# Optimization experiments

Hardware: AMD Instinct MI355X
Metric: run time of the kernel (lower is better)

## Reference

```python
"""Two-layer hybrid bidirectional encoder trunk.

Layer 0 (even): one combined input projection feeds three parallel head groups
  A: global grouped-query attention, per-head RMS-normalised q/k, 2-D axial rotary
     positions (row = t // GRID_W on the first half of each head, column = t % GRID_W
     on the second half), swept in 128-query blocks;
  B: +-128-token windowed grouped-query attention with a learned per-head sink logit
     and a shared T5 relative-position bias (32 log-spaced buckets), banded blocks;
  M: 4-head cross-attention into the memory tokens,
  plus a SiLU gate path; gate * concat(A, B, M) -> one output projection.
Layer 1 (odd): one combined input projection feeds
  C: 2-D neighbourhood attention (min(8, ROWS) x 16 clamped window on the token grid,
     key rows gathered per query grid row, learned per-head 2-D offset bias);
  M: 4-head memory cross-attention,
  plus a SiLU gate path; gate * concat(C, M) -> one output projection.
Pre-RMSNorm, plain residual adds, final RMSNorm.

Inputs: x (BATCH, SEQ, D_MODEL), mem (BATCH, 256, D_MODEL), parameters.
Output: (BATCH, SEQ, D_MODEL).
"""
import math
import jax, jax.numpy as jnp
from jax import lax
import numpy as np

D_MODEL = 1024
BATCH = 8
SEQ = 4096
DEPTH = 2

GRID_W = 64
HEAD_DIM = 64
BLOCK = 128
A_HEADS = 8
A_KV = 2
B_HEADS = 8
B_KV = 2
WINDOW = 128
C_HEADS = 16
NA_ROWS = 8
NA_COLS = 16
MEM_LEN = 256
M_HEADS = 4
M_HEAD_DIM = 128
MEM_W = M_HEADS * M_HEAD_DIM
REL_BUCKETS = 32
REL_MAX_DIST = 128
ROPE_THETA = 10000.0
EPS = 1e-6
MIX_EVEN = A_HEADS * HEAD_DIM + B_HEADS * HEAD_DIM + MEM_W
MIX_ODD = C_HEADS * HEAD_DIM + MEM_W
SPLIT_EVEN = [A_HEADS * HEAD_DIM, A_KV * HEAD_DIM, A_KV * HEAD_DIM,
              B_HEADS * HEAD_DIM, B_KV * HEAD_DIM, B_KV * HEAD_DIM,
              MEM_W, MIX_EVEN]
SPLIT_ODD = [C_HEADS * HEAD_DIM, C_HEADS * HEAD_DIM, C_HEADS * HEAD_DIM,
             MEM_W, MIX_ODD]
IN_EVEN = sum(SPLIT_EVEN)
IN_ODD = sum(SPLIT_ODD)
N_EVEN = (DEPTH + 1) // 2
N_ODD = DEPTH // 2


def rmsnorm(x, g):
    xf = x.astype(jnp.float32)
    y = xf * lax.rsqrt(jnp.mean(xf * xf, axis=-1, keepdims=True) + EPS)
    return (y * g.astype(jnp.float32)).astype(x.dtype)


def split_cols(z, sizes):
    offs = [int(v) for v in np.cumsum(sizes)[:-1]]
    return jnp.split(z, offs, axis=-1)


def _rotate_axis(xa, ang):
    x1, x2 = jnp.split(xa, 2, axis=-1)
    c = jnp.cos(ang)[None, :, None, :]
    s = jnp.sin(ang)[None, :, None, :]
    return jnp.concatenate([x1 * c - x2 * s, x1 * s + x2 * c], axis=-1)


def rope_2d(x, row, col):
    half = x.shape[-1] // 2
    nf = half // 2
    freqs = jnp.power(ROPE_THETA, -jnp.arange(nf, dtype=jnp.float32) / nf)
    xf = x.astype(jnp.float32)
    ang_r = row.astype(jnp.float32)[:, None] * freqs
    ang_c = col.astype(jnp.float32)[:, None] * freqs
    out = jnp.concatenate([_rotate_axis(xf[..., :half], ang_r),
                           _rotate_axis(xf[..., half:], ang_c)], axis=-1)
    return out.astype(x.dtype)


def t5_bucket(rel):
    nb = REL_BUCKETS // 2
    max_exact = nb // 2
    ret = jnp.where(rel > 0, nb, 0)
    n = jnp.abs(rel)
    nf = jnp.maximum(n, 1).astype(jnp.float32)
    large = max_exact + (jnp.log(nf / max_exact) / math.log(REL_MAX_DIST / max_exact)
                         * (nb - max_exact)).astype(jnp.int32)
    large = jnp.minimum(large, nb - 1)
    return ret + jnp.where(n < max_exact, n, large)


def global_gqa(q, k, v):
    B, S, Hq, dh = q.shape
    Hkv = k.shape[2]
    G = Hq // Hkv
    nb = S // BLOCK
    scale = dh ** -0.5
    qb = q.reshape(B, nb, BLOCK, Hkv, G, dh).transpose(1, 0, 2, 3, 4, 5)

    def one(qblk):
        s = jnp.einsum('bqkgd,bskd->bkgqs', qblk, k).astype(jnp.float32) * scale
        p = jax.nn.softmax(s, axis=-1).astype(v.dtype)
        return jnp.einsum('bkgqs,bskd->bqkgd', p, v)

    o = lax.map(one, qb)
    return o.transpose(1, 0, 2, 3, 4, 5).reshape(B, S, Hq * dh)


def window_gqa(q, k, v, sink, rel_bias):
    B, S, Hq, dh = q.shape
    Hkv = k.shape[2]
    G = Hq // Hkv
    nb = S // BLOCK
    span = BLOCK + 2 * WINDOW
    scale = dh ** -0.5
    kp = jnp.pad(k, ((0, 0), (WINDOW, WINDOW), (0, 0), (0, 0)))
    vp = jnp.pad(v, ((0, 0), (WINDOW, WINDOW), (0, 0), (0, 0)))
    qpos = jnp.arange(BLOCK)
    kpos = jnp.arange(span) - WINDOW
    rel = kpos[None, :] - qpos[:, None]
    band = jnp.abs(rel) <= WINDOW
    bias = rel_bias.astype(jnp.float32)[t5_bucket(rel)]
    bias = bias.transpose(2, 0, 1).reshape(Hkv, G, BLOCK, span)
    sk = sink.astype(jnp.float32).reshape(Hkv, G)[None, :, :, None, None]
    qb = q.reshape(B, nb, BLOCK, Hkv, G, dh).transpose(1, 0, 2, 3, 4, 5)

    def one(args):
        i, qblk = args
        start = i * BLOCK
        kb = lax.dynamic_slice_in_dim(kp, start, span, axis=1)
        vb = lax.dynamic_slice_in_dim(vp, start, span, axis=1)
        apos = start + kpos
        valid = band & (apos >= 0)[None, :] & (apos < S)[None, :]
        s = jnp.einsum('bqkgd,bskd->bkgqs', qblk, kb).astype(jnp.float32) * scale + bias
        s = jnp.where(valid, s, -jnp.inf)
        m = jnp.maximum(jnp.max(s, axis=-1, keepdims=True), sk)
        p = jnp.exp(s - m)
        denom = jnp.sum(p, axis=-1, keepdims=True) + jnp.exp(sk - m)
        return jnp.einsum('bkgqs,bskd->bqkgd', (p / denom).astype(v.dtype), vb)

    o = lax.map(one, (jnp.arange(nb), qb))
    return o.transpose(1, 0, 2, 3, 4, 5).reshape(B, S, Hq * dh)


def neighborhood_attn(q, k, v, rpb):
    B, S, H, dh = q.shape
    rows = S // GRID_W
    kr = min(NA_ROWS, rows)
    scale = dh ** -0.5
    qg = q.reshape(B, rows, GRID_W, H, dh)
    kg = k.reshape(B, rows, GRID_W, H, dh)
    vg = v.reshape(B, rows, GRID_W, H, dh)
    col = jnp.arange(GRID_W)
    cs = jnp.clip(col - NA_COLS // 2, 0, GRID_W - NA_COLS)
    colmask = (col[None, :] >= cs[:, None]) & (col[None, :] < cs[:, None] + NA_COLS)
    dc = jnp.clip(col[None, :] - col[:, None] + NA_COLS - 1, 0, 2 * NA_COLS - 2)
    rpb_cols = rpb.astype(jnp.float32)[:, :, dc]

    def one(r):
        rs = jnp.clip(r - kr // 2, 0, rows - kr)
        kblk = lax.dynamic_slice_in_dim(kg, rs, kr, axis=1)
        vblk = lax.dynamic_slice_in_dim(vg, rs, kr, axis=1)
        qblk = lax.dynamic_index_in_dim(qg, r, axis=1, keepdims=False)
        dr = rs + jnp.arange(kr) - r + NA_ROWS - 1
        bias = jnp.take(rpb_cols, dr, axis=1).transpose(0, 2, 1, 3)
        s = jnp.einsum('bqhd,bikhd->bhqik', qblk, kblk).astype(jnp.float32) * scale + bias
        s = jnp.where(colmask[:, None, :], s, -jnp.inf)
        p = jax.nn.softmax(s.reshape(B, H, GRID_W, kr * GRID_W), axis=-1)
        p = p.reshape(B, H, GRID_W, kr, GRID_W).astype(v.dtype)
        return jnp.einsum('bhqik,bikhd->bqhd', p, vblk)

    o = lax.map(one, jnp.arange(rows))
    return o.transpose(1, 0, 2, 3, 4).reshape(B, S, H * dh)


def memory_attn(q, mk, mv):
    B, S, Hm, dm = q.shape
    s = jnp.einsum('bshd,bmhd->bhsm', q, mk).astype(jnp.float32) * (dm ** -0.5)
    p = jax.nn.softmax(s, axis=-1).astype(mv.dtype)
    return jnp.einsum('bhsm,bmhd->bshd', p, mv).reshape(B, S, Hm * dm)


def setup_inputs(seed: int = 0) -> dict:
    key = jax.random.key(seed)
    ks = jax.random.split(key, 16)
    f32 = jnp.float32
    nrm = lambda k, shp: jax.random.normal(k, shp, dtype=f32)
    return {
        "x": nrm(ks[0], (BATCH, SEQ, D_MODEL)),
        "mem": nrm(ks[1], (BATCH, MEM_LEN, D_MODEL)),
        "norm_gain": 1.0 + 0.05 * nrm(ks[2], (DEPTH, D_MODEL)),
        "mem_norm_gain": 1.0 + 0.05 * nrm(ks[3], (D_MODEL,)),
        "w_in_even": nrm(ks[4], (N_EVEN, D_MODEL, IN_EVEN)) * D_MODEL ** -0.5,
        "w_out_even": nrm(ks[5], (N_EVEN, MIX_EVEN, D_MODEL)) * MIX_EVEN ** -0.5,
        "q_norm_a": 1.0 + 0.05 * nrm(ks[6], (N_EVEN, HEAD_DIM)),
        "k_norm_a": 1.0 + 0.05 * nrm(ks[7], (N_EVEN, HEAD_DIM)),
        "sink_b": 0.5 * nrm(ks[8], (N_EVEN, B_HEADS)),
        "rel_bias": 0.5 * nrm(ks[9], (REL_BUCKETS, B_HEADS)),
        "w_in_odd": nrm(ks[10], (N_ODD, D_MODEL, IN_ODD)) * D_MODEL ** -0.5,
        "w_out_odd": nrm(ks[11], (N_ODD, MIX_ODD, D_MODEL)) * MIX_ODD ** -0.5,
        "rpb_c": 0.5 * nrm(ks[12], (N_ODD, C_HEADS, 2 * NA_ROWS - 1, 2 * NA_COLS - 1)),
        "w_mem_kv": nrm(ks[13], (DEPTH, D_MODEL, 2 * MEM_W)) * D_MODEL ** -0.5,
        "final_norm_gain": 1.0 + 0.05 * nrm(ks[14], (D_MODEL,)),
    }


def reference(x, mem, norm_gain, mem_norm_gain, w_in_even, w_out_even, q_norm_a, k_norm_a,
              sink_b, rel_bias, w_in_odd, w_out_odd, rpb_c, w_mem_kv, final_norm_gain):
    B, S, _ = x.shape
    t = jnp.arange(S)
    grid_row = t // GRID_W
    grid_col = t % GRID_W
    memn = rmsnorm(mem, mem_norm_gain)
    Mlen = mem.shape[1]
    for l in range(DEPTH):
        h = rmsnorm(x, norm_gain[l])
        mk, mv = jnp.split(memn @ w_mem_kv[l], 2, axis=-1)
        mk = mk.reshape(B, Mlen, M_HEADS, M_HEAD_DIM)
        mv = mv.reshape(B, Mlen, M_HEADS, M_HEAD_DIM)
        if l % 2 == 0:
            e = l // 2
            qa, ka, va, qb, kb, vb, qm, gate = split_cols(h @ w_in_even[e], SPLIT_EVEN)
            qa = rope_2d(rmsnorm(qa.reshape(B, S, A_HEADS, HEAD_DIM), q_norm_a[e]), grid_row, grid_col)
            ka = rope_2d(rmsnorm(ka.reshape(B, S, A_KV, HEAD_DIM), k_norm_a[e]), grid_row, grid_col)
            ya = global_gqa(qa, ka, va.reshape(B, S, A_KV, HEAD_DIM))
            yb = window_gqa(qb.reshape(B, S, B_HEADS, HEAD_DIM),
                            kb.reshape(B, S, B_KV, HEAD_DIM),
                            vb.reshape(B, S, B_KV, HEAD_DIM), sink_b[e], rel_bias)
            ym = memory_attn(qm.reshape(B, S, M_HEADS, M_HEAD_DIM), mk, mv)
            y = jnp.concatenate([ya, yb, ym], axis=-1) * jax.nn.silu(gate)
            x = x + y @ w_out_even[e]
        else:
            o = l // 2
            qc, kc, vc, qm, gate = split_cols(h @ w_in_odd[o], SPLIT_ODD)
            yc = neighborhood_attn(qc.reshape(B, S, C_HEADS, HEAD_DIM),
                                   kc.reshape(B, S, C_HEADS, HEAD_DIM),
                                   vc.reshape(B, S, C_HEADS, HEAD_DIM), rpb_c[o])
            ym = memory_attn(qm.reshape(B, S, M_HEADS, M_HEAD_DIM), mk, mv)
            y = jnp.concatenate([yc, ym], axis=-1) * jax.nn.silu(gate)
            x = x + y @ w_out_odd[o]
    return rmsnorm(x, final_norm_gain)
```

## Files before the change

### kernel.hip

```cpp
#include <hip/hip_runtime.h>
#include <hip/hip_bf16.h>
#include <cstdio>
#include <cstdint>
#include <cmath>

#define LAS __attribute__((address_space(3)))
#define DEV __device__ __forceinline__
typedef unsigned short bf16_t;
typedef short bf16x8 __attribute__((ext_vector_type(8)));
typedef short s16x4 __attribute__((ext_vector_type(4)));
typedef float f32x4 __attribute__((ext_vector_type(4)));
typedef float f32x16 __attribute__((ext_vector_type(16)));
typedef unsigned u32x4 __attribute__((ext_vector_type(4)));
typedef unsigned u32x2 __attribute__((ext_vector_type(2)));

constexpr int NB = 8, SEQ = 4096, DM = 1024, MTOK = NB * SEQ, MEML = 256;
constexpr int IN0 = 3584, IN1 = 5120, MIX = 1536;
constexpr float EPSN = 1e-6f;
constexpr float LOG2E = 1.4426950408889634f;
constexpr float C2_64 = 0.125f * LOG2E;
constexpr float C2_128 = 0.08838834764831845f * LOG2E;
constexpr int Z0_QA = 0, Z0_KA = 512, Z0_VA = 640, Z0_QB = 768, Z0_KB = 1280, Z0_VB = 1408, Z0_QM = 1536, Z0_G = 2048;
constexpr int Z1_QC = 0, Z1_KC = 1024, Z1_VC = 2048, Z1_QM = 3072, Z1_G = 3584;

// ... 356 lines not shown
    for (int r = 0; r < 16; ++r) { const int orow = crow(r, hi); const float rli = 1.0f / wsf[32 + orow];
#pragma unroll
        for (int d0 = 0; d0 < NDB; ++d0) stg[orow * D + d0 * 32 + r32] = (bf16_t)f2bf(o[d0][r] * rli); }
    asm volatile("s_waitcnt lgkmcnt(0)" ::: "memory");
    constexpr int CPR = D / 8, NIT = (32 * CPR) / 64;
#pragma unroll
    for (int i = 0; i < NIT; ++i) { const int idx = i * 64 + lane, row = idx / CPR, ch = idx % CPR;
        const u32x4 ov = *(const LAS u32x4*)(stg + row * D + ch * 8);
        bf16_t* gp = Ow + (long)row * opitch + ch * 8;
        const u32x4 gv = *(const u32x4*)gp; u32x4 w;
#pragma unroll
        for (int q = 0; q < 4; ++q) w[q] = pk2(bflo(ov[q]) * bflo(gv[q]), bfhi(ov[q]) * bfhi(gv[q]));
        if (do_store) *(u32x4*)gp = w; }
    asm volatile("s_waitcnt lgkmcnt(0)\n\ts_barrier" ::: "memory");
}
#undef SBAR

struct FDense {
    static constexpr bool has_init = false;
    DEV long tile_row(int j) const { return 64L * j; }
    DEV bool active(int) const { return true; }
    DEV float init_m() const { return 0.f; }
    DEV void apply(f32x16&, f32x16&, int) const {}
};
struct FWindow {
    static constexpr bool has_init = true;
    int t_lo; int qpos0; float sink_l2; LAS const float* tab; int r32, hi;
    DEV long tile_row(int j) const { return t_lo + 64L * j; }
    DEV bool active(int) const { return true; }
    DEV float init_m() const { return sink_l2; }
    DEV void apply(f32x16& p0, f32x16& p1, int j) const {
        LAS const float* tp = tab + (t_lo + 64 * j - qpos0 - r32 + 191 + 4 * hi);
#pragma unroll
        for (int r = 0; r < 16; ++r) { const int o = (r & 3) + 8 * (r >> 2); p0[r] += tp[o]; p1[r] += tp[32 + o]; }
    }
};
struct FNeigh {
    static constexpr bool has_init = false;
    int kr_lo, rq, rs, cq, cs; LAS const float* rpbh; int hi;
    DEV long tile_row(int j) const { return 64L * (kr_lo + j); }
    DEV bool active(int j) const { const int kr = kr_lo + j; return kr >= rs && kr <= rs + 7; }
    DEV float init_m() const { return 0.f; }
    DEV void apply(f32x16& p0, f32x16& p1, int j) const {
        const int dr = kr_lo + j - rq + 7; LAS const float* tp = rpbh + dr * 32;
#pragma unroll
        for (int r = 0; r < 16; ++r) { const int kc = (r & 3) + 8 * (r >> 2) + 4 * hi;
            { const int dc = kc - cq + 15; const bool ok = (unsigned)(kc - cs) < 16u; const float b = tp[dc & 31]; p0[r] = ok ? p0[r] + b : NEG_INF; }
            { const int k2 = kc + 32; const int dc = k2 - cq + 15; const bool ok = (unsigned)(k2 - cs) < 16u; const float b = tp[dc & 31]; p1[r] = ok ? p1[r] + b : NEG_INF; } }
    }
};
}


#define GAS __attribute__((address_space(1)))
#define XB_TMO      128
#define XB_XCNT(j)  (256  + 64 * (j))
#define XB_XSUB(j)  (1280 + 64 * (j))
#define XB_XGEN(j)  (2304 + 64 * (j))
#define XB_TOP      3328
#define XB_TOPGEN   3392
#define XCD_BAR_WORDS 3456
#define XB_SPIN_CAP (1u << 18)
__device__ __forceinline__ unsigned xb_ld(unsigned* p)              { return __hip_atomic_load(p, __ATOMIC_RELAXED, __HIP_MEMORY_SCOPE_AGENT); }
__device__ __forceinline__ unsigned xb_add(unsigned* p, unsigned v) { return __hip_atomic_fetch_add(p, v, __ATOMIC_RELAXED, __HIP_MEMORY_SCOPE_AGENT); }
__device__ __forceinline__ unsigned xb_xcc_id() { return (unsigned)__builtin_amdgcn_s_getreg((3 << 11) | 20) & 0xFu; }
#define XB_SPIN(cond, bar) do { unsigned _sp = 0; while (cond) { __builtin_amdgcn_s_sleep(1); \
    if ((++_sp & 255u) == 0u) { if (xb_ld(&(bar)[XB_TMO])) break; if (_sp > XB_SPIN_CAP) { atomicAdd(&(bar)[XB_TMO], 1u); break; } } } } while (0)
struct XcdBarrier { unsigned* bar; unsigned x; volatile LAS unsigned* st; };
__device__ __forceinline__ XcdBarrier xcd_barrier_post(unsigned* bar, volatile LAS unsigned* st) {
    XcdBarrier b; b.bar = bar; b.x = xb_xcc_id(); b.st = st;
    if (threadIdx.x == 0) (void)xb_add(&bar[XB_XCNT(b.x)], 1u);
    return b;
}
__device__ __forceinline__ void xcd_barrier_complete(unsigned* bar, unsigned x, unsigned& nloc, unsigned& nx) {
    const unsigned G = gridDim.x * gridDim.y * gridDim.z;
    unsigned sum, cnt, mine, sp = 0u;
    for (;;) {
        sum = 0u; cnt = 0u; mine = 0u;
#pragma unroll
        for (unsigned j = 0; j < 16; ++j) { const unsigned c = xb_ld(&bar[XB_XCNT(j)]); sum += c; cnt += (c > 0u) ? 1u : 0u; mine = (j == x) ? c : mine; }
        if (sum == G) break;
        __builtin_amdgcn_s_sleep(1);
        if ((++sp & 255u) == 0u) { if (xb_ld(&bar[XB_TMO])) break; if (sp > XB_SPIN_CAP) { atomicAdd(&bar[XB_TMO], 1u); break; } }
    }
    nloc = mine > 0u ? mine : 1u; nx = cnt > 0u ? cnt : 1u;
}
__device__ __forceinline__ void xcd_barrier(const XcdBarrier& b) {
    asm volatile("s_waitcnt vmcnt(0)" ::: "memory");
    __syncthreads();
    if (threadIdx.x == 0) {
        unsigned* bar = b.bar;
        __builtin_amdgcn_s_waitcnt(0);
        unsigned nloc = b.st[0], nx = b.st[1];
        if (nloc == 0u) { xcd_barrier_complete(bar, b.x, nloc, nx); b.st[0] = nloc; b.st[1] = nx; }
        const unsigned old = xb_add(&bar[XB_XSUB(b.x)], 1u);
        const unsigned gen = old / nloc;
        if (old + 1u == (gen + 1u) * nloc) {
            __builtin_amdgcn_fence(__ATOMIC_RELEASE, "agent");
            asm volatile("s_waitcnt vmcnt(0)" ::: "memory");
            const unsigned og = xb_add(&bar[XB_TOP], 1u);
            const unsigned tg = og / nx;
            if (og + 1u == (tg + 1u) * nx) xb_add(&bar[XB_TOPGEN], 1u);
            else XB_SPIN(xb_ld(&bar[XB_TOPGEN]) == tg, bar);
            __builtin_amdgcn_fence(__ATOMIC_ACQUIRE, "agent");
            xb_add(&bar[XB_XGEN(b.x)], 1u);
            asm volatile("s_waitcnt vmcnt(0)" ::: "memory");
// ... 86 lines not shown
            const f32x4* xr = (const f32x4*)(mem + (size_t)m * DM) + lane; const f32x4* gr = (const f32x4*)mem_gain + lane; f32x4 v[4]; float s = 0.f;
#pragma unroll
            for (int j = 0; j < 4; ++j) { v[j] = xr[64 * j]; s += (v[j][0] * v[j][0] + v[j][1] * v[j][1]) + (v[j][2] * v[j][2] + v[j][3] * v[j][3]); }
            s = wave_sum(s); const float rstd = 1.0f / sqrtf(s * (1.0f / DM) + EPSN);
            u32x2* o8 = (u32x2*)(MEMN + (size_t)m * DM) + lane;
#pragma unroll
            for (int j = 0; j < 4; ++j) { const f32x4 g4 = gr[64 * j]; const f32x4 y = v[j] * rstd * g4; u32x2 w; w.x = pk2(y[0], y[1]); w.y = pk2(y[2], y[3]); o8[64 * j] = w; }
        }
        if (bx == 0) {
            for (int i = tid; i < 1024; i += NWAVES * 64) { const int p = i >> 4, k = i & 15;
                const float fr = (float)pow(10000.0, -(double)k / 16.0); const float ang = (float)p * fr;
                tab[TAB_COS + i] = (float)cos((double)ang); tab[TAB_SIN + i] = (float)sin((double)ang); }
            for (int i = tid; i < 8 * 384; i += NWAVES * 64) { const int h = i / 384, e = i % 384; const int rel = e - 191;
                float v = -__builtin_huge_valf();
                if (rel >= -128 && rel <= 128) v = rel_bias[t5_bucket(rel) * 8 + h] * LOG2E;
                tab[TAB_BIASB + i] = v; }
            for (int i = tid; i < 16 * 15 * 32; i += NWAVES * 64) { const int dc = i & 31, hd = i >> 5;
                tab[TAB_RPB + i] = dc < 31 ? rpb_c[hd * 31 + dc] * LOG2E : 0.f; }
        }
    }
    SEAM(0);

#if PROBE_REP & 2
    if (IN(1)) {
        { pg8::Gemm g{XB, WIN0, MTOK, IN0, DM, DM}; pg8::StaticOrder S; S.init(MTOK, IN0, G, bx);
          pg8::EpiIn E{Z, IN0, SSQ0, 0, q_norm, k_norm, tab};
          pg8::gemm_phase<pg8::EpiIn, pg8::StaticOrder, true>(ldsl, g, S, E); }
        { pg8::Gemm g{MEMN, WMKV, NB * MEML, 2 * DM, DM, DM}; pg8::StaticOrder S; S.init(NB * MEML, 2 * DM, G, bx);
          pg8::EpiPlain E{MKV, 2 * DM};
          pg8::gemm_phase<pg8::EpiPlain, pg8::StaticOrder, true>(ldsl, g, S, E); }
    }
#endif
    if (IN(1)) {
        { pg8::Gemm g{XB, WIN0, MTOK, IN0, DM, DM}; pg8::StaticOrder S; S.init(MTOK, IN0, G, bx);
          pg8::EpiIn E{Z, IN0, SSQ0, 0, q_norm, k_norm, tab};
          pg8::gemm_phase<pg8::EpiIn, pg8::StaticOrder, true>(ldsl, g, S, E); }
        { pg8::Gemm g{MEMN, WMKV, NB * MEML, 2 * DM, DM, DM}; pg8::StaticOrder S; S.init(NB * MEML, 2 * DM, G, bx);
          pg8::EpiPlain E{MKV, 2 * DM};
          pg8::gemm_phase<pg8::EpiPlain, pg8::StaticOrder, true>(ldsl, g, S, E); }
    }
    SEAM(1);

    if (IN(2)) {
        LAS float* ltab = (LAS float*)(ldsl + LDS_TAB_OFF);
        for (int i = tid; i < 8 * 384; i += NWAVES * 64) ltab[i] = tab[TAB_BIASB + i];
        __syncthreads();
        const int r32 = lane & 31, hi = lane >> 5;
        { constexpr int NU = NB * 8 * 16; const int per = (NU + G - 1) / G;
          for (int rep_ = 0; rep_ < ((PROBE_REP & 4) ? 2 : 1); ++rep_) { const bool st_ = (rep_ == ((PROBE_REP & 4) ? 1 : 0)) || args.ph_hi > 100;
          for (int uid = vcu * per; uid < NU && uid < (vcu + 1) * per; ++uid) {
              const int qb = uid & 15, h = (uid >> 4) & 7, b = uid >> 7, kvh = h >> 2;
              const size_t rowb = (size_t)b * SEQ;
              const bf16_t* Qw = Z + (rowb + qb * 256 + wave * 32) * IN0 + Z0_QA + h * 64;
              sa::FDense f;
              sa::unit<64, sa::FDense>((char*)lds, Qw, IN0, Z + rowb * IN0 + Z0_KA + kvh * 64, Z + rowb * IN0 + Z0_VA + kvh * 64, IN0, SEQ / 64, f,
                                       Z + (rowb + qb * 256 + wave * 32) * IN0 + Z0_G + h * 64, IN0, st_);
          } } }
        { constexpr int NU = NB * 2 * 64; const int per = (NU + G - 1) / G;
          for (int rep_ = 0; rep_ < ((PROBE_REP & 8) ? 2 : 1); ++rep_) { const bool st_ = (rep_ == ((PROBE_REP & 8) ? 1 : 0)) || args.ph_hi > 100;
          for (int uid = vcu * per; uid < NU && uid < (vcu + 1) * per; ++uid) {
              const int qc = uid & 63, kvh = (uid >> 6) & 1, b = uid >> 7; const int q0 = qc * 64, h = kvh * 4 + (wave >> 1);
              const size_t rowb = (size_t)b * SEQ; const int qpos0 = q0 + 32 * (wave & 1);
              const int t_lo = q0 - 128 < 0 ? 0 : q0 - 128, t_hi = q0 + 192 > SEQ ? SEQ : q0 + 192;
              sa::FWindow f{t_lo, qpos0, sink_b[h] * LOG2E, ltab + h * 384, r32, hi};
              sa::unit<64, sa::FWindow>((char*)lds, Z + (rowb + qpos0) * IN0 + Z0_QB + h * 64, IN0, Z + rowb * IN0 + Z0_KB + kvh * 64, Z + rowb * IN0 + Z0_VB + kvh * 64, IN0, (t_hi - t_lo) / 64, f,
                                        Z + (rowb + qpos0) * IN0 + Z0_G + 512 + h * 64, IN0, st_);
          } } }
        { constexpr int NU = NB * 4 * 16; const int per = (NU + G - 1) / G;
          for (int rep_ = 0; rep_ < ((PROBE_REP & 16) ? 2 : 1); ++rep_) { const bool st_ = (rep_ == ((PROBE_REP & 16) ? 1 : 0)) || args.ph_hi > 100;
          for (int uid = vcu * per; uid < NU && uid < (vcu + 1) * per; ++uid) {
              const int qb = uid & 15, hm = (uid >> 4) & 3, b = uid >> 6; const size_t rowb = (size_t)b * SEQ;
              sa::FDense f;
              sa::unit<128, sa::FDense>((char*)lds, Z + (rowb + qb * 256 + wave * 32) * IN0 + Z0_QM + hm * 128, IN0, MKV + (size_t)b * MEML * 2048 + hm * 128, MKV + (size_t)b * MEML * 2048 + 512 + hm * 128, 2048, MEML / 64, f,
                                        Z + (rowb + qb * 256 + wave * 32) * IN0 + Z0_G + 1024 + hm * 128, IN0, st_);
          } } }
    }
    SEAM(2);

#if PROBE_REP & 32
    if (IN(3)) {
        pg8::Gemm g{Z + Z0_G, WOUT0, MTOK, DM, MIX, IN0}; pg8::StaticOrder S; S.init(MTOK, DM, G, bx);
        pg8::EpiOut E{x, out, XB, SSQ1};
        pg8::gemm_phase<pg8::EpiOut, pg8::StaticOrder, true>(ldsl, g, S, E);
    }
#endif
    if (IN(3)) {
        pg8::Gemm g{Z + Z0_G, WOUT0, MTOK, DM, MIX, IN0}; pg8::StaticOrder S; S.init(MTOK, DM, G, bx);
        pg8::EpiOut E{x, out, XB, SSQ1};
        pg8::gemm_phase<pg8::EpiOut, pg8::StaticOrder, true>(ldsl, g, S, E);
    }
    SEAM(3);

#if PROBE_REP & 64
    if (IN(4)) {
        pg8::Gemm g{XB, WIN1, MTOK, IN1, DM, DM}; pg8::StaticOrder S; S.init(MTOK, IN1, G, bx);
        pg8::EpiIn E{Z, IN1, SSQ1, 1, q_norm, k_norm, tab};
        pg8::gemm_phase<pg8::EpiIn, pg8::StaticOrder, true>(ldsl, g, S, E);
    }
#endif
    if (IN(4)) {
        pg8::Gemm g{XB, WIN1, MTOK, IN1, DM, DM}; pg8::StaticOrder S; S.init(MTOK, IN1, G, bx);
        pg8::EpiIn E{Z, IN1, SSQ1, 1, q_norm, k_norm, tab};
        pg8::gemm_phase<pg8::EpiIn, pg8::StaticOrder, true>(ldsl, g, S, E);
    }
    SEAM(4);

    if (IN(5)) {
        LAS float* ltab = (LAS float*)(ldsl + LDS_TAB_OFF);
        for (int i = tid; i < 16 * 15 * 32; i += NWAVES * 64) ltab[i] = tab[TAB_RPB + i];
        __syncthreads();
        const int r32 = lane & 31, hi = lane >> 5;
        { constexpr int NU = NB * 16 * 16; const int per = (NU + G - 1) / G;
          for (int rep_ = 0; rep_ < ((PROBE_REP & 128) ? 2 : 1); ++rep_) { const bool st_ = (rep_ == ((PROBE_REP & 128) ? 1 : 0)) || args.ph_hi > 100;
          for (int uid = vcu * per; uid < NU && uid < (vcu + 1) * per; ++uid) {
              const int rg = uid & 15, h = (uid >> 4) & 15, b = uid >> 8; const size_t rowb = (size_t)b * SEQ;
              const int r0 = 4 * rg, rq = r0 + (wave >> 1), cq = 32 * (wave & 1) + r32;
              auto clip = [](int v, int a, int c) { return v < a ? a : (v > c ? c : v); };
              const int kr_lo = clip(r0 - 4, 0, 56), kr_hi = clip(r0 + 3 - 4, 0, 56) + 7;
              sa::FNeigh f{kr_lo, rq, clip(rq - 4, 0, 56), cq, clip(cq - 8, 0, 48), ltab + h * 15 * 32, hi};
              const size_t qrow = rowb + rq * 64 + 32 * (wave & 1);
              sa::unit<64, sa::FNeigh>((char*)lds, Z + qrow * IN1 + Z1_QC + h * 64, IN1, Z + rowb * IN1 + Z1_KC + h * 64, Z + rowb * IN1 + Z1_VC + h * 64, IN1, kr_hi - kr_lo + 1, f,
                                       Z + qrow * IN1 + Z1_G + h * 64, IN1, st_);
          } } }
        { constexpr int NU = NB * 4 * 16; const int per = (NU + G - 1) / G;
          for (int rep_ = 0; rep_ < ((PROBE_REP & 256) ? 2 : 1); ++rep_) { const bool st_ = (rep_ == ((PROBE_REP & 256) ? 1 : 0)) || args.ph_hi > 100;
          for (int uid = vcu * per; uid < NU && uid < (vcu + 1) * per; ++uid) {
              const int qb = uid & 15, hm = (uid >> 4) & 3, b = uid >> 6; const size_t rowb = (size_t)b * SEQ;
              sa::FDense f;
              sa::unit<128, sa::FDense>((char*)lds, Z + (rowb + qb * 256 + wave * 32) * IN1 + Z1_QM + hm * 128, IN1, MKV + (size_t)b * MEML * 2048 + 1024 + hm * 128, MKV + (size_t)b * MEML * 2048 + 1024 + 512 + hm * 128, 2048, MEML / 64, f,
                                        Z + (rowb + qb * 256 + wave * 32) * IN1 + Z1_G + 1024 + hm * 128, IN1, st_);
          } } }
    }
    SEAM(5);

    if (IN(6)) {
        pg8::Gemm g{Z + Z1_G, WOUT1, MTOK, DM, MIX, IN1}; pg8::StaticOrder S; S.init(MTOK, DM, G, bx);
        pg8::EpiOut E{out, out, XB, SSQ2};
        pg8::gemm_phase<pg8::EpiOut, pg8::StaticOrder, true>(ldsl, g, S, E);
    }
    SEAM(6);

    if (IN(7)) {
        for (int m = gw; m < MTOK; m += NGW) {
            f32x4* xr = (f32x4*)(out + (size_t)m * DM) + lane; const f32x4* gr = (const f32x4*)fin_gain + lane;
            float s = lane < 16 ? SSQ2[(size_t)m * 16 + lane] : 0.f; s = wave_sum(s);
            const float rstd = 1.0f / sqrtf(s * (1.0f / DM) + EPSN);
#pragma unroll
            for (int j = 0; j < 4; ++j) { const f32x4 v = xr[64 * j]; xr[64 * j] = v * rstd * gr[64 * j]; }
        }
    }
#undef IN
#undef SEAM
}

#ifndef MK_N_LAUNCHES
#define MK_N_LAUNCHES 1
#endif
extern "C" void kernel_launch(void* const* d_in, const int* in_sizes, int n_in, void* d_out, int out_size, void* d_ws, size_t ws_size, hipStream_t stream) {
    static int grid = 0;
    if (grid == 0) {
        if (n_in != 15 || out_size != MTOK * DM || ws_size < WS_END) { fprintf(stderr, "kernel_launch: unexpected shapes (n_in %d out %d ws %zu)\n", n_in, out_size, ws_size); grid = -1; return; }
        int dev = 0, cus = 0, per_cu = 0;
        hipGetDevice(&dev); hipDeviceGetAttribute(&cus, hipDeviceAttributeMultiprocessorCount, dev);
        hipFuncSetAttribute((const void*)fwd_kernel, hipFuncAttributeMaxDynamicSharedMemorySize, LDS_BYTES);
        hipOccupancyMaxActiveBlocksPerMultiprocessor(&per_cu, (const void*)fwd_kernel, NWAVES * 64, LDS_BYTES);
        (void)hipGetLastError();
        if (per_cu < 1) { fprintf(stderr, "kernel_launch: occupancy query says %d blocks per CU\n", per_cu); per_cu = 1; }
        grid = cus;
    }
    if (grid < 0) return;
    Args a{};
    for (int i = 0; i < 15; ++i) a.in[i] = (const float*)d_in[i];
    a.out = (float*)d_out; a.ws = (unsigned char*)d_ws;
    if (hipMemsetAsync((char*)d_ws + WS_CTL, 0, CTL_ZERO_BYTES, stream) != hipSuccess) { fprintf(stderr, "kernel_launch: memset of the control words failed\n"); return; }
    if (MK_N_LAUNCHES == 1) {
// ... 7 lines not shown
```

Before: 1.863 ms.

## Add specialised global-attention and neighbourhood-attention kernels with deep DMA pipelines

Replaces the generic attention unit for head group A with a hand-scheduled global GQA kernel. It uses a triple-buffered direct global-to-LDS K/V pipeline, interleaves QK^T and PV MFMAs with the exponentials, and only rescales when the running max grows past a threshold. Neighbourhood attention gets its own kernel on 16x16x32 MFMAs with a 6-slot, 5-deep K/V prefetch ring and a padded per-head bias table. Work units are also remapped to two query rows each, and the bias table is reloaded only when the head changes. These changes target load latency and scheduling stalls, at the cost of much more complex, fragile inline-asm code and a lazy-rescale numeric shortcut.

```diff
diff --git a/kernel.hip b/kernel.hip
--- a/kernel.hip
+++ b/kernel.hip
@@ -432,6 +432,315 @@
 }
 
 
+namespace ga {
+using bf16=bf16_t;
+constexpr int D=64,DM=IN0;
+constexpr int NW=8,QBLK=32,QB=QBLK*NW,KVBLK=64;
+__device__ __forceinline__ int crow(int r,int hi){return (r&3)+8*(r>>2)+4*hi;}
+#define SBAR() __builtin_amdgcn_sched_barrier(0)
+constexpr int NSLOT=3, SLOTB=8192;
+constexpr int LDS_K=0, LDS_V=NSLOT*SLOTB, LDS_WS=2*NSLOT*SLOTB, LDS_OST=LDS_WS+NW*64*4, GA_LDS_BYTES=LDS_OST+NW*4096;
+constexpr float C2=0.125f*1.4426950408889634f;
+__device__ __forceinline__ void glds16(const void*gsrc,unsigned lds_dst){unsigned keep;
+  asm volatile("s_mov_b32 %0, m0\n\ts_mov_b32 m0, %2\n\ts_nop 0\n\tglobal_load_lds_dwordx4 %1, off\n\ts_mov_b32 m0, %0":"=&s"(keep):"v"(gsrc),"s"(lds_dst):"memory");}
+__device__ __forceinline__ float max3f(float a,float b,float c){float r;asm("v_max3_f32 %0, %1, %2, %3":"=v"(r):"v"(a),"v"(b),"v"(c));return r;}
+__device__ __forceinline__ float max2f(float a,float b){float r;asm("v_max_f32_e32 %0, %1, %2":"=v"(r):"v"(a),"v"(b));return r;}
+__device__ __forceinline__ float fadd_s(float a,float b){float r;asm("v_add_f32_e32 %0, %1, %2":"=v"(r):"v"(a),"v"(b));return r;}
+__device__ __forceinline__ float fsub_s(float a,float b){float r;asm("v_sub_f32_e32 %0, %1, %2":"=v"(r):"v"(a),"v"(b));return r;}
+__device__ __forceinline__ unsigned cvtpk_s(float lo,float hi){f32x2_t v={lo,hi};bf16x2_t b=__builtin_convertvector(v,bf16x2_t);return __builtin_bit_cast(unsigned,b);}
+#define WAIT_BAR(N) asm volatile("s_waitcnt vmcnt(" #N ") lgkmcnt(0)\n\ts_barrier":::"memory")
+
+__device__ __forceinline__ void qkt(f32x16&p0,f32x16&p1,const char*Kslot,const bf16x8*qr,const f32x16&negm,int r32,int hi){
+  const char*kb=Kslot+hi*1024+r32*16;
+  #pragma unroll
+  for(int d0=0;d0<4;++d0){
+    const bf16x8 b0=*reinterpret_cast<const bf16x8*>(kb+d0*2048);
+    const bf16x8 b1=*reinterpret_cast<const bf16x8*>(kb+d0*2048+512);
+    if(d0==0){p0=__builtin_amdgcn_mfma_f32_32x32x16_bf16(b0,qr[0],negm,0,0,0);p1=__builtin_amdgcn_mfma_f32_32x32x16_bf16(b1,qr[0],negm,0,0,0);}
+    else{p0=__builtin_amdgcn_mfma_f32_32x32x16_bf16(b0,qr[d0],p0,0,0,0);p1=__builtin_amdgcn_mfma_f32_32x32x16_bf16(b1,qr[d0],p1,0,0,0);}}
+}
+typedef __attribute__((address_space(3))) const char* lds_cptr;
+typedef short v4i16_t __attribute__((ext_vector_type(4)));
+__device__ __forceinline__ void kload8(bf16x8*kf,lds_cptr kp){
+  kf[0]=*(const __attribute__((address_space(3))) bf16x8*)(kp);      kf[1]=*(const __attribute__((address_space(3))) bf16x8*)(kp+512);
+  kf[2]=*(const __attribute__((address_space(3))) bf16x8*)(kp+2048); kf[3]=*(const __attribute__((address_space(3))) bf16x8*)(kp+2560);
+  kf[4]=*(const __attribute__((address_space(3))) bf16x8*)(kp+4096); kf[5]=*(const __attribute__((address_space(3))) bf16x8*)(kp+4608);
+  kf[6]=*(const __attribute__((address_space(3))) bf16x8*)(kp+6144); kf[7]=*(const __attribute__((address_space(3))) bf16x8*)(kp+6656);
+}
+__device__ __forceinline__ void kload2(bf16x8*kf,lds_cptr kp,int j){ kf[2*j]=*(const __attribute__((address_space(3))) bf16x8*)(kp+j*2048); kf[2*j+1]=*(const __attribute__((address_space(3))) bf16x8*)(kp+j*2048+512); }
+__device__ __forceinline__ s16x4 vtr(lds_cptr p){ return __builtin_bit_cast(s16x4,__builtin_amdgcn_ds_read_tr16_b64_v4i16((__attribute__((address_space(3))) v4i16_t*)p)); }
+__device__ __forceinline__ float rowmax(const f32x16&p0,const f32x16&p1){
+  float a=max3f(p0[0],p0[1],p1[0]),b=max3f(p0[2],p0[3],p1[1]);a=max3f(a,p1[2],p1[3]);
+  #pragma unroll
+  for(int r=4;r<16;r+=4){a=max3f(a,p0[r],p0[r+1]);b=max3f(b,p0[r+2],p0[r+3]);a=max3f(a,p1[r],p1[r+1]);b=max3f(b,p1[r+2],p1[r+3]);}
+  const float m=max2f(a,b);
+  auto rr=__builtin_amdgcn_permlane32_swap(__float_as_uint(m),__float_as_uint(m),false,false);
+  return max2f(__uint_as_float(rr[0]),__uint_as_float(rr[1]));
+}
+__device__ __forceinline__ void pv(f32x16*o,int vb,bf16x8 pa0,bf16x8 pa1,bf16x8 pa2,bf16x8 pa3){
+  #pragma unroll
+  for(int d0=0;d0<2;++d0){s16x4 lo[4],hi[4];
+    #pragma unroll
+    for(int ks=0;ks<4;++ks){
+      asm volatile("ds_read_b64_tr_b16 %0,%1 offset:%c2":"=&v"(lo[ks]):"v"(vb),"i"(d0*4096+ks*1024):"memory");
+      asm volatile("ds_read_b64_tr_b16 %0,%1 offset:%c2":"=&v"(hi[ks]):"v"(vb),"i"(d0*4096+ks*1024+512):"memory");}
+    asm volatile("s_waitcnt lgkmcnt(0)":::"memory");SBAR();
+    #define PK(k) (bf16x8){lo[k][0],lo[k][1],lo[k][2],lo[k][3],hi[k][0],hi[k][1],hi[k][2],hi[k][3]}
+    o[d0]=__builtin_amdgcn_mfma_f32_32x32x16_bf16(pa0,PK(0),o[d0],0,0,0);
+    o[d0]=__builtin_amdgcn_mfma_f32_32x32x16_bf16(pa1,PK(1),o[d0],0,0,0);
+    o[d0]=__builtin_amdgcn_mfma_f32_32x32x16_bf16(pa2,PK(2),o[d0],0,0,0);
+    o[d0]=__builtin_amdgcn_mfma_f32_32x32x16_bf16(pa3,PK(3),o[d0],0,0,0);
+    #undef PK
+  }
+}
+
+template<int THRL> __device__ __forceinline__ void attn_unit(const bf16*Qw,const bf16*__restrict__ Kh,const bf16*__restrict__ Vh,bf16*Ow,char*shm,bool do_store){
+  const int tid=threadIdx.x,lane=tid&63,r32=lane&31,hi=lane>>5; const int wid=__builtin_amdgcn_readfirstlane(tid>>6);
+  const unsigned lds0=(unsigned)(uintptr_t)shm;
+  LAS float*wsf=(LAS float*)((LAS char*)shm+LDS_WS)+wid*64;
+  const bf16*ksrc=Kh+(long)lane*DM+wid*8;
+  const bf16*vsrc=Vh+(long)(16*(wid&3)+(lane>>2))*DM+(wid>>2)*32+(lane&3)*8;
+  const unsigned kdst=lds0+LDS_K+wid*1024, vdst=lds0+LDS_V+wid*1024;
+  #define DMA_K(t,slot) glds16(ksrc+(long)(t)*KVBLK*DM,(unsigned)__builtin_amdgcn_readfirstlane(kdst+(slot)))
+  #define DMA_V(t,slot) glds16(vsrc+(long)(t)*KVBLK*DM,(unsigned)__builtin_amdgcn_readfirstlane(vdst+(slot)))
+  const int vb0=(int)(lds0+LDS_V)+((lane>>4)&1)*32+(lane&3)*8+(4*hi+((lane&15)>>2))*64;
+  const char*Kbase=shm+LDS_K; bf16x8 kf[8];
+  const lds_cptr shm3=(lds_cptr)shm; const lds_cptr kp0=shm3+LDS_K+hi*1024+r32*16; const lds_cptr vp0=shm3+LDS_V+((lane>>4)&1)*32+(lane&3)*8+(4*hi+((lane&15)>>2))*64;
+  constexpr int NT=SEQ/KVBLK;
+  DMA_K(0,0);DMA_V(0,0);DMA_K(1,SLOTB);
+  bf16x8 qr[4];
+  #pragma unroll
+  for(int d0=0;d0<4;++d0)qr[d0]=*reinterpret_cast<const bf16x8*>(&Qw[(long)r32*DM+d0*16+hi*8]);
+  float mhat=0.f,l_reg=0.f;f32x16 o[2];o[0]=f32x16{};o[1]=f32x16{};f32x16 negm=f32x16{};asm volatile("":"+v"(negm));
+  #define CMASK(P0,P1,t) do{}while(0)
+  bool resc=false;
+  #define START(P0,P1) do{ const float rm=rowmax(P0,P1); resc=false; \
+    { const float dl=rm; mhat=fadd_s(mhat,dl); \
+      _Pragma("unroll") for(int r=0;r<16;++r){P0[r]=fsub_s(P0[r],dl);P1[r]=fsub_s(P1[r],dl);} \
+      _Pragma("unroll") for(int r=0;r<16;++r)negm[r]=-mhat; asm volatile("":"+v"(negm)); } \
+    _Pragma("unroll") for(int r=0;r<16;++r)P0[r]=__builtin_amdgcn_exp2f(P0[r]); }while(0)
+  #define RESC() do{ if(resc){ asm volatile("s_waitcnt lgkmcnt(0)":::"memory"); \
+      _Pragma("unroll") for(int d_=0;d_<2;++d_) _Pragma("unroll") for(int r=0;r<16;++r)o[d_][r]*=wsf[crow(r,hi)]; } }while(0)
+  f32x16 pA0,pA1,pB0,pB1;
+  int sl_prev=0,sl_cur=0,sl_next=SLOTB;
+  #define ROT() do{sl_prev=sl_cur;sl_cur=sl_next;sl_next=(sl_next==(NSLOT-1)*SLOTB)?0:sl_next+SLOTB;}while(0)
+  DMA_K(2,2*SLOTB);
+  WAIT_BAR(3);
+  qkt(pA0,pA1,Kbase,qr,negm,r32,hi);asm volatile("s_nop 15\n\ts_nop 7":"+v"(pA0),"+v"(pA1));CMASK(pA0,pA1,0);
+  START(pA0,pA1);
+  _Pragma("unroll") for(int r=0;r<16;++r)pA1[r]=__builtin_amdgcn_exp2f(pA1[r]);
+  WAIT_BAR(0);
+  DMA_K(3,0);DMA_V(1,SLOTB);
+  ROT();
+  kload8(kf,kp0+sl_cur);
+  WAIT_BAR(2);
+  s16x4 vlo[8],vhi[8]; u32x4 pw0,pw1,pw2,pw3;
+  #define PKW(P,B) cvtpk_s(P[B],P[B+1])
+  #define PAF(k) __builtin_bit_cast(bf16x8,pw##k)
+  #define VFR(i) (bf16x8){vlo[i][0],vlo[i][1],vlo[i][2],vlo[i][3],vhi[i][0],vhi[i][1],vhi[i][2],vhi[i][3]}
+  #define PIN(x) asm volatile("":"+v"(x))
+  #define MX3(a,b,c) __builtin_fmaxf(__builtin_fmaxf((a),(b)),(c))
+  #define GAPA(MF,A0,A1,A2,A3,W0,W1,PW) do{ MF; sacc+=A0; sacc+=A1; sacc+=A2; sacc+=A3; PIN(sacc); W0; W1; PIN(PW); SBAR(); }while(0)
+  #define EX(v) __builtin_amdgcn_exp2f(v)
+  #define GAPB(MF,X,B) do{ MF; X[B]=EX(X[B]); X[B+1]=EX(X[B+1]); X[B+2]=EX(X[B+2]); X[B+3]=EX(X[B+3]); PIN(X); SBAR(); }while(0)
+  #define VRD(i) do{ vlo[i]=vtr(vp_+(((i)>>2)*4096+((i)&3)*1024)); vhi[i]=vtr(vp_+(((i)>>2)*4096+((i)&3)*1024+512)); }while(0)
+  #define KRD(G,j) do{ if(G){ kload2(kf,kp0+sl_next,j); SBAR(); } }while(0)
+  #define STEP(C0,C1,P0,P1,t,GK,GV,GL) do{ SBAR(); \
+    const lds_cptr vp_=vp0+sl_prev; \
+    VRD(0); SBAR(); float sacc=(P0[0]+P0[1]); \
+    GAPA(C0=__builtin_amdgcn_mfma_f32_32x32x16_bf16(kf[0],qr[0],negm,0,0,0), P0[2],P0[3],P0[4],P0[5],     pw0[0]=PKW(P0,0), pw0[1]=PKW(P0,2), pw0); \
+    VRD(4); SBAR(); GAPA(C1=__builtin_amdgcn_mfma_f32_32x32x16_bf16(kf[1],qr[0],negm,0,0,0), P0[6],P0[7],P0[8],P0[9],     pw0[2]=PKW(P0,4), pw0[3]=PKW(P0,6), pw0); \
+    VRD(1); SBAR(); GAPA(C0=__builtin_amdgcn_mfma_f32_32x32x16_bf16(kf[2],qr[1],C0,0,0,0),   P0[10],P0[11],P0[12],P0[13], pw1[0]=PKW(P0,8), pw1[1]=PKW(P0,10), pw1); \
+    VRD(5); SBAR(); GAPA(C1=__builtin_amdgcn_mfma_f32_32x32x16_bf16(kf[3],qr[1],C1,0,0,0),   P0[14],P0[15],P1[0],P1[1],   pw1[2]=PKW(P0,12),pw1[3]=PKW(P0,14), pw1); \
+    VRD(2); SBAR(); GAPA(C0=__builtin_amdgcn_mfma_f32_32x32x16_bf16(kf[4],qr[2],C0,0,0,0),   P1[2],P1[3],P1[4],P1[5],     pw2[0]=PKW(P1,0), pw2[1]=PKW(P1,2), pw2); \
+    VRD(6); SBAR(); GAPA(C1=__builtin_amdgcn_mfma_f32_32x32x16_bf16(kf[5],qr[2],C1,0,0,0),   P1[6],P1[7],P1[8],P1[9],     pw2[2]=PKW(P1,4), pw2[3]=PKW(P1,6), pw2); \
+    VRD(3); SBAR(); GAPA(C0=__builtin_amdgcn_mfma_f32_32x32x16_bf16(kf[6],qr[3],C0,0,0,0),   P1[10],P1[11],P1[12],P1[13], pw3[0]=PKW(P1,8), pw3[1]=PKW(P1,10), pw3); \
+    VRD(7); SBAR(); GAPA(C1=__builtin_amdgcn_mfma_f32_32x32x16_bf16(kf[7],qr[3],C1,0,0,0),   P1[14],P1[15],0.f,0.f,       pw3[2]=PKW(P1,12),pw3[3]=PKW(P1,14), pw3); \
+    l_reg+=sacc; \
+    if(GK){DMA_K((t)+3,sl_cur);} if(GV){DMA_V((t)+1,sl_next);} \
+    CMASK(C0,C1,t); \
+    { float a=MX3(C0[0],C0[1],C1[0]),b=MX3(C0[2],C0[3],C1[1]); a=MX3(a,C1[2],C1[3]); \
+      _Pragma("unroll") for(int r=4;r<16;r+=4){a=MX3(a,C0[r],C0[r+1]);b=MX3(b,C0[r+2],C0[r+3]);a=MX3(a,C1[r],C1[r+1]);b=MX3(b,C1[r+2],C1[r+3]);} \
+      float rm=__builtin_fmaxf(a,b); { auto rr=__builtin_amdgcn_permlane32_swap(__float_as_uint(rm),__float_as_uint(rm),false,false); rm=__builtin_fmaxf(__uint_as_float(rr[0]),__uint_as_float(rr[1])); } \
+      resc=false; \
+      if(__builtin_expect(__any(rm>(float)THRL),0)){ const float dl=__builtin_fmaxf(rm,0.f); mhat+=dl; \
+        _Pragma("unroll") for(int r=0;r<16;++r){C0[r]-=dl;C1[r]-=dl;} \
+        _Pragma("unroll") for(int r=0;r<16;++r)negm[r]=-mhat; asm volatile("":"+v"(negm)); \
+        const float f=__builtin_amdgcn_exp2f(-dl); l_reg*=f; if(hi==0)wsf[r32]=f; resc=true; } } \
+    SBAR(); \
+    GAPB(o[0]=__builtin_amdgcn_mfma_f32_32x32x16_bf16(PAF(0),VFR(0),o[0],0,0,0), C0,0); \
+    GAPB(o[1]=__builtin_amdgcn_mfma_f32_32x32x16_bf16(PAF(0),VFR(4),o[1],0,0,0), C0,4); \
+    KRD(GL,0); GAPB(o[0]=__builtin_amdgcn_mfma_f32_32x32x16_bf16(PAF(1),VFR(1),o[0],0,0,0), C0,8); \
+    KRD(GL,1); GAPB(o[1]=__builtin_amdgcn_mfma_f32_32x32x16_bf16(PAF(1),VFR(5),o[1],0,0,0), C0,12); \
+    KRD(GL,2); GAPB(o[0]=__builtin_amdgcn_mfma_f32_32x32x16_bf16(PAF(2),VFR(2),o[0],0,0,0), C1,0); \
+    KRD(GL,3); GAPB(o[1]=__builtin_amdgcn_mfma_f32_32x32x16_bf16(PAF(2),VFR(6),o[1],0,0,0), C1,4); \
+    GAPB(o[0]=__builtin_amdgcn_mfma_f32_32x32x16_bf16(PAF(3),VFR(3),o[0],0,0,0), C1,8); \
+    GAPB(o[1]=__builtin_amdgcn_mfma_f32_32x32x16_bf16(PAF(3),VFR(7),o[1],0,0,0), C1,12); \
+    }while(0)
+  int t=1;
+  #undef CMASK
+  #define CMASK(P0,P1,t) do{}while(0)
+  for(;t+5<NT;t+=2){
+    STEP(pB0,pB1,pA0,pA1,t,true,true,true);     WAIT_BAR(2); RESC(); ROT();
+    STEP(pA0,pA1,pB0,pB1,t+1,true,true,true);   WAIT_BAR(2); RESC(); ROT();
+  }
+  #undef CMASK
+  #define CMASK(P0,P1,t) do{}while(0)
+  #define ENDW(tt) do{ if((tt)+3<NT){WAIT_BAR(2);} else if((tt)+2<NT){WAIT_BAR(1);} else {WAIT_BAR(0);} }while(0)
+  for(;t+1<NT;t+=2){
+    STEP(pB0,pB1,pA0,pA1,t,(t+3<NT),(t+1<NT),(t+1<NT));       ENDW(t);   RESC(); ROT();
+    STEP(pA0,pA1,pB0,pB1,t+1,(t+4<NT),(t+2<NT),(t+2<NT));     ENDW(t+1); RESC(); ROT();
+  }
+  STEP(pB0,pB1,pA0,pA1,NT-1,false,false,false); RESC();
+  { float sacc=pB0[0]+pB0[1]; _Pragma("unroll") for(int r=2;r<16;++r)sacc+=pB0[r]; _Pragma("unroll") for(int r=0;r<16;++r)sacc+=pB1[r]; l_reg+=sacc;
+    pw0=(u32x4){PKW(pB0,0),PKW(pB0,2),PKW(pB0,4),PKW(pB0,6)};pw1=(u32x4){PKW(pB0,8),PKW(pB0,10),PKW(pB0,12),PKW(pB0,14)};pw2=(u32x4){PKW(pB1,0),PKW(pB1,2),PKW(pB1,4),PKW(pB1,6)};pw3=(u32x4){PKW(pB1,8),PKW(pB1,10),PKW(pB1,12),PKW(pB1,14)};
+    SBAR(); pv(o,vb0+sl_cur,PAF(0),PAF(1),PAF(2),PAF(3)); }
+  #undef PKW
+  #undef PAF
+  #undef VFR
+  #undef PIN
+  #undef MX3
+  #undef GAPA
+  #undef GAPB
+  #undef EX
+  #undef VRD
+  #undef KRD
+  #undef STEP
+  #undef ENDW
+  {auto rr=__builtin_amdgcn_permlane32_swap(__float_as_uint(l_reg),__float_as_uint(l_reg),false,false);l_reg=__uint_as_float(rr[0])+__uint_as_float(rr[1]);}
+  if(hi==0)wsf[32+r32]=l_reg;asm volatile("s_waitcnt lgkmcnt(0)":::"memory");
+  float rli[16];
+  #pragma unroll
+  for(int r=0;r<16;++r)rli[r]=__builtin_amdgcn_rcpf(wsf[32+crow(r,hi)]);
+  { LAS bf16*stg=(LAS bf16*)((LAS char*)shm+LDS_OST)+wid*2048;
+    #pragma unroll
+    for(int r=0;r<16;++r){const int orow=crow(r,hi);
+      #pragma unroll
+      for(int d0=0;d0<2;++d0)stg[orow*64+d0*32+r32]=(bf16)f2bf(o[d0][r]*rli[r]);}
+    asm volatile("s_waitcnt lgkmcnt(0)":::"memory");
+    #pragma unroll
+    for(int i=0;i<4;++i){const int row=i*8+(lane>>3),ch=lane&7; const u32x4 v=*(const LAS u32x4*)(stg+row*64+ch*8);
+      bf16*gp=Ow+(long)row*DM+ch*8; const u32x4 gv=*(const u32x4*)gp; u32x4 w;
+      #pragma unroll
+      for(int q_=0;q_<4;++q_)w[q_]=pk2(bflo(v[q_])*bflo(gv[q_]),bfhi(v[q_])*bfhi(gv[q_]));
+      if(do_store)*(u32x4*)gp=w;} }
+  asm volatile("s_waitcnt lgkmcnt(0)\n\ts_barrier":::"memory");
+  #undef DMA_K
+  #undef DMA_V
+  #undef CMASK
+  #undef START
+  #undef RESC
+  #undef ROT
+}
+constexpr int ATTN_LDS_BYTES=GA_LDS_BYTES;
+#undef SBAR
+#undef WAIT_BAR
+}
+
+namespace na {
+typedef LAS const char* lds_cptr;
+constexpr int SLOT = 16384, NS = 6, PD = 5, OFF_TAB = NS * SLOT;
+constexpr float NEG_INF = -__builtin_huge_valf();
+DEV int clip(int v, int a, int c) { return v < a ? a : (v > c ? c : v); }
+__device__ __forceinline__ void unit(char* shm, const bf16_t* Zb, int h, int r0, bool do_store) {
+    constexpr float THR = 8.0f;
+    const int tid = threadIdx.x, lane = tid & 63, q = lane & 15, g = lane >> 4; const int wid = __builtin_amdgcn_readfirstlane(tid >> 6);
+    const unsigned lds0 = (unsigned)(uintptr_t)shm; const lds_cptr shm3 = (lds_cptr)shm;
+    LAS const float* ltab = (LAS const float*)(shm3 + OFF_TAB);
+    const int rq = r0 + (wid >> 2), g4 = wid & 3, cq = 16 * g4 + q;
+    const int kb = g4 == 0 ? 0 : (g4 == 1 ? 8 : (g4 == 2 ? 24 : 32));
+    const int kr_lo = clip(r0 - 4, 0, 56), kr_hi = clip(r0 - 3, 0, 56) + 7, nt = kr_hi - kr_lo + 1;
+    const int rs = clip(rq - 4, 0, 56), cs = clip(cq - 8, 0, 48);
+    const bf16_t* Kb = Zb + Z1_KC + h * 64; const bf16_t* Vb = Zb + Z1_VC + h * 64;
+    const bf16_t* Qrow = Zb + (long)(rq * 64 + cq) * IN1 + Z1_QC + h * 64;
+    bf16x8 qf[2];
+#pragma unroll
+    for (int s_ = 0; s_ < 2; ++s_) qf[s_] = *reinterpret_cast<const bf16x8*>(Qrow + 32 * s_ + 8 * g);
+    const long dsrc = (long)(8 * wid + (lane >> 3)) * IN1 + (((lane & 7) ^ (lane >> 3)) << 3);
+#define NA_DMA(j, slotoff) do { const long tok_ = (long)(kr_lo + (j)) * 64 * IN1 + dsrc; \
+    sa::glds16(Kb + tok_, (unsigned)__builtin_amdgcn_readfirstlane(lds0 + (slotoff) + wid * 1024)); \
+    sa::glds16(Vb + tok_, (unsigned)__builtin_amdgcn_readfirstlane(lds0 + (slotoff) + 8192 + wid * 1024)); } while (0)
+    NA_DMA(0, 0); NA_DMA(1, SLOT); NA_DMA(2, 2 * SLOT); NA_DMA(3, 3 * SLOT); NA_DMA(4, 4 * SLOT);
+    float mhat = 0.f, l_reg = 0.f; bool started = false;
+    f32x4 OT[4];
+#pragma unroll
+    for (int d = 0; d < 4; ++d) OT[d] = (f32x4){0.f, 0.f, 0.f, 0.f};
+    f32x4 negm = (f32x4){0.f, 0.f, 0.f, 0.f};
+    const int mb = kb + 4 * g - cs;
+    const int tbase = kb - cq + 31 + 4 * g;
+    const int koff0 = (kb + q) * 128 + ((g ^ (q & 7)) << 4), koff1 = (kb + q) * 128 + (((4 + g) ^ (q & 7)) << 4);
+    const int vrow = kb + 4 * g + (q >> 2), vx = vrow & 7, vp = q & 3;
+    unsigned voff[4];
+#pragma unroll
+    for (int db = 0; db < 4; ++db) voff[db] = (unsigned)(8192 + vrow * 128 + (((2 * db + (vp >> 1)) ^ vx) << 4) + (vp & 1) * 8);
+    int so = 0, sop = PD * SLOT;
+    for (int j = 0; j < nt; ++j) {
+        const int nafter = (nt - 1 - j) < (PD - 1) ? (nt - 1 - j) : (PD - 1);
+        if (nafter == 4) asm volatile("s_waitcnt vmcnt(8) lgkmcnt(0)\n\ts_barrier" ::: "memory");
+        else if (nafter == 3) asm volatile("s_waitcnt vmcnt(6) lgkmcnt(0)\n\ts_barrier" ::: "memory");
+        else if (nafter == 2) asm volatile("s_waitcnt vmcnt(4) lgkmcnt(0)\n\ts_barrier" ::: "memory");
+        else if (nafter == 1) asm volatile("s_waitcnt vmcnt(2) lgkmcnt(0)\n\ts_barrier" ::: "memory");
+        else asm volatile("s_waitcnt vmcnt(0) lgkmcnt(0)\n\ts_barrier" ::: "memory");
+        if (j + PD < nt) NA_DMA(j + PD, sop);
+        const int kr = kr_lo + j;
+        if (kr >= rs && kr <= rs + 7) {
+            const lds_cptr kp = shm3 + so;
+            const bf16x8 a00 = *(const LAS bf16x8*)(kp + koff0), a01 = *(const LAS bf16x8*)(kp + koff0 + 2048), a10 = *(const LAS bf16x8*)(kp + koff1), a11 = *(const LAS bf16x8*)(kp + koff1 + 2048);
+            f32x4 S0 = __builtin_amdgcn_mfma_f32_16x16x32_bf16(a00, qf[0], negm, 0, 0, 0); S0 = __builtin_amdgcn_mfma_f32_16x16x32_bf16(a10, qf[1], S0, 0, 0, 0);
+            f32x4 S1 = __builtin_amdgcn_mfma_f32_16x16x32_bf16(a01, qf[0], negm, 0, 0, 0); S1 = __builtin_amdgcn_mfma_f32_16x16x32_bf16(a11, qf[1], S1, 0, 0, 0);
+            LAS const float* tp = ltab + (kr - rq + 7) * 64 + tbase;
+#pragma unroll
+            for (int r = 0; r < 4; ++r) {
+                S0[r] = ((unsigned)(mb + r) < 16u) ? S0[r] + tp[r] : NEG_INF;
+                S1[r] = ((unsigned)(mb + 16 + r) < 16u) ? S1[r] + tp[16 + r] : NEG_INF; }
+            float rm = fmaxf(fmaxf(fmaxf(S0[0], S0[1]), fmaxf(S0[2], S0[3])), fmaxf(fmaxf(S1[0], S1[1]), fmaxf(S1[2], S1[3])));
+            rm = fmaxf(rm, __shfl_xor(rm, 16)); rm = fmaxf(rm, __shfl_xor(rm, 32));
+            if (!started) {
+                const float dl = (rm == NEG_INF) ? 0.f : rm; mhat = dl;
+#pragma unroll
+                for (int r = 0; r < 4; ++r) { S0[r] -= dl; S1[r] -= dl; negm[r] = -mhat; }
+                started = true;
+            } else if (__any(rm > THR)) {
+                const float dl = fmaxf(rm, 0.f); mhat += dl;
+                const float fs = __builtin_amdgcn_exp2f(-dl); l_reg *= fs;
+#pragma unroll
+                for (int r = 0; r < 4; ++r) { S0[r] -= dl; S1[r] -= dl; negm[r] = -mhat; }
+#pragma unroll
+                for (int d = 0; d < 4; ++d) OT[d] = OT[d] * fs;
+            }
+#pragma unroll
+            for (int r = 0; r < 4; ++r) { S0[r] = __builtin_amdgcn_exp2f(S0[r]); S1[r] = __builtin_amdgcn_exp2f(S1[r]); }
+            l_reg += ((S0[0] + S0[1]) + (S0[2] + S0[3])) + ((S1[0] + S1[1]) + (S1[2] + S1[3]));
+            u32x4 pw; pw[0] = pk2(S0[0], S0[1]); pw[1] = pk2(S0[2], S0[3]); pw[2] = pk2(S1[0], S1[1]); pw[3] = pk2(S1[2], S1[3]);
+            const bf16x8 pf = __builtin_bit_cast(bf16x8, pw);
+            const unsigned vb = lds0 + (unsigned)so;
+            s16x4 lo[4], hv[4];
+#pragma unroll
+            for (int db = 0; db < 4; ++db) {
+                asm volatile("ds_read_b64_tr_b16 %0, %1" : "=&v"(lo[db]) : "v"(vb + voff[db]) : "memory");
+                asm volatile("ds_read_b64_tr_b16 %0, %1 offset:2048" : "=&v"(hv[db]) : "v"(vb + voff[db]) : "memory"); }
+            asm volatile("s_waitcnt lgkmcnt(0)" ::: "memory"); __builtin_amdgcn_sched_barrier(0);
+#pragma unroll
+            for (int db = 0; db < 4; ++db) {
+                const bf16x8 vf = (bf16x8){lo[db][0], lo[db][1], lo[db][2], lo[db][3], hv[db][0], hv[db][1], hv[db][2], hv[db][3]};
+                OT[db] = __builtin_amdgcn_mfma_f32_16x16x32_bf16(vf, pf, OT[db], 0, 0, 0);
+            }
+        }
+        so = so == (NS - 1) * SLOT ? 0 : so + SLOT; sop = sop == (NS - 1) * SLOT ? 0 : sop + SLOT;
+    }
+#undef NA_DMA
+    l_reg += __shfl_xor(l_reg, 16); l_reg += __shfl_xor(l_reg, 32);
+    const float rl = 1.0f / l_reg;
+    bf16_t* gp = (bf16_t*)Zb + (long)(rq * 64 + cq) * IN1 + Z1_G + h * 64 + 4 * g;
+#pragma unroll
+    for (int db = 0; db < 4; ++db) { const u32x2 gv = *(const u32x2*)(gp + 16 * db); const f32x4 o = OT[db] * rl; u32x2 w;
+        w.x = pk2(o[0] * bflo(gv.x), o[1] * bfhi(gv.x)); w.y = pk2(o[2] * bflo(gv.y), o[3] * bfhi(gv.y));
+        if (do_store) *(u32x2*)(gp + 16 * db) = w; }
+    asm volatile("s_waitcnt lgkmcnt(0)\n\ts_barrier" ::: "memory");
+}
+}
+
+
 #define GAS __attribute__((address_space(1)))
 #define XB_TMO      128
 #define XB_XCNT(j)  (256  + 64 * (j))
@@ -624,9 +933,7 @@
               const int qb = uid & 15, h = (uid >> 4) & 7, b = uid >> 7, kvh = h >> 2;
               const size_t rowb = (size_t)b * SEQ;
               const bf16_t* Qw = Z + (rowb + qb * 256 + wave * 32) * IN0 + Z0_QA + h * 64;
-              sa::FDense f;
-              sa::unit<64, sa::FDense>((char*)lds, Qw, IN0, Z + rowb * IN0 + Z0_KA + kvh * 64, Z + rowb * IN0 + Z0_VA + kvh * 64, IN0, SEQ / 64, f,
-                                       Z + (rowb + qb * 256 + wave * 32) * IN0 + Z0_G + h * 64, IN0, st_);
+              ga::attn_unit<8>(Qw, Z + rowb * IN0 + Z0_KA + kvh * 64, Z + rowb * IN0 + Z0_VA + kvh * 64, Z + (rowb + qb * 256 + wave * 32) * IN0 + Z0_G + h * 64, (char*)lds, st_);
           } } }
         { constexpr int NU = NB * 2 * 64; const int per = (NU + G - 1) / G;
           for (int rep_ = 0; rep_ < ((PROBE_REP & 8) ? 2 : 1); ++rep_) { const bool st_ = (rep_ == ((PROBE_REP & 8) ? 1 : 0)) || args.ph_hi > 100;
@@ -678,21 +985,20 @@
     SEAM(4);
 
     if (IN(5)) {
-        LAS float* ltab = (LAS float*)(ldsl + LDS_TAB_OFF);
-        for (int i = tid; i < 16 * 15 * 32; i += NWAVES * 64) ltab[i] = tab[TAB_RPB + i];
-        __syncthreads();
-        const int r32 = lane & 31, hi = lane >> 5;
-        { constexpr int NU = NB * 16 * 16; const int per = (NU + G - 1) / G;
+        { constexpr int NU = NB * 16 * 32; const int per = (NU + G - 1) / G;
           for (int rep_ = 0; rep_ < ((PROBE_REP & 128) ? 2 : 1); ++rep_) { const bool st_ = (rep_ == ((PROBE_REP & 128) ? 1 : 0)) || args.ph_hi > 100;
-          for (int uid = vcu * per; uid < NU && uid < (vcu + 1) * per; ++uid) {
-              const int rg = uid & 15, h = (uid >> 4) & 15, b = uid >> 8; const size_t rowb = (size_t)b * SEQ;
-              const int r0 = 4 * rg, rq = r0 + (wave >> 1), cq = 32 * (wave & 1) + r32;
-              auto clip = [](int v, int a, int c) { return v < a ? a : (v > c ? c : v); };
-              const int kr_lo = clip(r0 - 4, 0, 56), kr_hi = clip(r0 + 3 - 4, 0, 56) + 7;
-              sa::FNeigh f{kr_lo, rq, clip(rq - 4, 0, 56), cq, clip(cq - 8, 0, 48), ltab + h * 15 * 32, hi};
-              const size_t qrow = rowb + rq * 64 + 32 * (wave & 1);
-              sa::unit<64, sa::FNeigh>((char*)lds, Z + qrow * IN1 + Z1_QC + h * 64, IN1, Z + rowb * IN1 + Z1_KC + h * 64, Z + rowb * IN1 + Z1_VC + h * 64, IN1, kr_hi - kr_lo + 1, f,
-                                       Z + qrow * IN1 + Z1_G + h * 64, IN1, st_);
+          int cur_h = -1;
+          for (int it = 0; it < per; ++it) {
+              const int uid = (G == 256) ? (((vcu >> 5) * per + it) * 32 + (vcu & 31)) : (vcu * per + it);
+              if (uid >= NU) break;
+              const int rp = uid & 31, h = (uid >> 5) & 15, b = uid >> 9;
+              if (h != cur_h) {
+                  LAS float* lt = (LAS float*)(ldsl + na::OFF_TAB);
+                  for (int i = tid; i < 15 * 64; i += NWAVES * 64) { const int dr = i >> 6, dc = (i & 63) - 16; lt[i] = (dc >= 0 && dc < 31) ? tab[TAB_RPB + (h * 15 + dr) * 32 + dc] : 0.f; }
+                  cur_h = h;
+                  asm volatile("s_waitcnt vmcnt(0) lgkmcnt(0)\n\ts_barrier" ::: "memory");
+              }
+              na::unit((char*)lds, Z + (size_t)b * SEQ * IN1, h, 2 * rp, st_);
           } } }
         { constexpr int NU = NB * 4 * 16; const int per = (NU + G - 1) / G;
           for (int rep_ = 0; rep_ < ((PROBE_REP & 256) ? 2 : 1); ++rep_) { const bool st_ = (rep_ == ((PROBE_REP & 256) ? 1 : 0)) || args.ph_hi > 100;
```

Result: faster. 1.706 ms (-8.4%).
